# Optimization experiments

Measured on AMD Instinct MI355X. Metric: run time of the kernel, lower is better.

The kernel has to match this reference:

```python
import math
import jax, jax.numpy as jnp
from jax import lax
import numpy as np

D_MODEL = 1024
BATCH = 2
SEQ = 8192
DEPTH = 2
DEC_BATCH = 32
DEC_SEQ = 4
PAST_LEN = 16384

N_MIXERS = 4
MIX_W = D_MODEL // N_MIXERS
N_HEADS_MIX = 4
HEAD_DIM = MIX_W // N_HEADS_MIX
DILATIONS = ((128, 1), (512, 4), (2048, 16))
MAX_WINDOW = max(w for w, _ in DILATIONS)
ATTN_BLOCK = 128
N_BUCKETS = 32
MAX_DISTANCE = MAX_WINDOW
MLSTM_CHUNK = 128
HGRN_CHUNK = 16
MLP_CHUNK = 128
D_FF = 4 * D_MODEL
EPS = 1e-6
NEG = -1e30
LB_FLOOR = 1e-30

SPLIT_SIZES = (MIX_W, MIX_W, MIX_W,
               MIX_W, MIX_W, MIX_W, MIX_W, N_HEADS_MIX, N_HEADS_MIX,
               MIX_W, MIX_W,
               MIX_W, MIX_W, MIX_W, MIX_W)
D_IN = sum(SPLIT_SIZES)
SPLIT_POINTS = tuple(int(c) for c in np.cumsum(SPLIT_SIZES)[:-1])


def rmsnorm(x, g):
    xf = x.astype(jnp.float32)
    y = xf * lax.rsqrt(jnp.mean(xf * xf, axis=-1, keepdims=True) + EPS)
    return (y * g.astype(jnp.float32)).astype(x.dtype)


def headnorm(h, g):
    return rmsnorm(h, g.reshape(N_HEADS_MIX, HEAD_DIM))


def rel_bucket(dist):
    max_exact = N_BUCKETS // 2
    d = jnp.maximum(dist, 1).astype(jnp.float32)
    large = max_exact + (jnp.log(d / max_exact) / math.log(MAX_DISTANCE / max_exact)
                         * (N_BUCKETS - max_exact)).astype(jnp.int32)
    large = jnp.clip(large, max_exact, N_BUCKETS - 1)
    return jnp.where(dist < max_exact, dist, large)


def _to_chunks(a, L):
    B, T, H = a.shape[:3]
    a = a.astype(jnp.float32).reshape((B, T // L, L, H) + a.shape[3:])
    return jnp.moveaxis(a, (1, 3), (0, 2))


def _from_chunks(a):
    nc, B, H, L = a.shape[:4]
    a = jnp.moveaxis(a, (0, 2), (1, 3))
    return a.reshape((B, nc * L, H) + a.shape[4:])


def dilated_window_attention(q, k, v, k_past, v_past, rel_bias):
    B, T, H, dh = q.shape
    P = k_past.shape[1]
    pad = MAX_WINDOW - P
    f32 = jnp.float32
    zeros = jnp.zeros((B, pad, H, dh), f32)
    kp = jnp.concatenate([zeros, k_past.astype(f32), k.astype(f32)], axis=1)
    vp = jnp.concatenate([zeros, v_past.astype(f32), v.astype(f32)], axis=1)
    qf = q.astype(f32) * (HEAD_DIM ** -0.5)
    qb = ATTN_BLOCK if T % ATTN_BLOCK == 0 else T
    nb = T // qb
    patterns = []
    for w, d in DILATIONS:
        offs = jnp.arange(w // d + 1, dtype=jnp.int32) * d
        bias = rel_bias[rel_bucket(offs)].T.astype(f32)
        patterns.append((offs, bias))

    def block(s):
        qblk = lax.dynamic_slice_in_dim(qf, s, qb, axis=1)
        qpos = MAX_WINDOW + s + jnp.arange(qb, dtype=jnp.int32)
        lses, outs = [], []
        for offs, bias in patterns:
            idx = qpos[:, None] - offs[None, :]
            kg = jnp.take(kp, idx, axis=1, mode='clip')
            vg = jnp.take(vp, idx, axis=1, mode='clip')
            logits = jnp.einsum('bqhd,bqjhd->bhqj', qblk, kg) + bias[None, :, None, :]
            logits = jnp.where((idx >= pad)[None, None], logits, NEG)
            m = jnp.max(logits, axis=-1, keepdims=True)
            p = jnp.exp(logits - m)
            den = jnp.sum(p, axis=-1)
            o = jnp.einsum('bhqj,bqjhd->bqhd', p, vg) / jnp.transpose(den, (0, 2, 1))[..., None]
            lses.append(jnp.transpose(m[..., 0] + jnp.log(den), (0, 2, 1)))
            outs.append(o)
        wts = jax.nn.softmax(jnp.stack(lses, 0), axis=0)
        return jnp.einsum('pbqh,pbqhd->bqhd', wts, jnp.stack(outs, 0))

    out = lax.map(block, jnp.arange(nb, dtype=jnp.int32) * qb)
    return jnp.moveaxis(out, 0, 1).reshape(B, T, H, dh)


def mlstm_chunkwise(q, k, v, i_pre, log_f, C0, n0, m0):
    B, T, H, dh = q.shape
    L = MLSTM_CHUNK if T % MLSTM_CHUNK == 0 else T
    qc, kc, vc = _to_chunks(q, L), _to_chunks(k, L) * (dh ** -0.5), _to_chunks(v, L)
    ic, fc = _to_chunks(i_pre, L), _to_chunks(log_f, L)
    causal = jnp.tril(jnp.ones((L, L), bool))

    def step(carry, xs):
        C, n, m = carry
        qt, kt, vt, it, ft = xs
        b = jnp.cumsum(ft, axis=-1)
        D = jnp.where(causal, b[..., :, None] - b[..., None, :] + it[..., None, :], NEG)
        g = b + m[..., None]
        m_t = jnp.maximum(g, jnp.max(D, axis=-1))
        Dexp = jnp.exp(D - m_t[..., None])
        gexp = jnp.exp(g - m_t)
        S = jnp.einsum('bhtd,bhsd->bhts', qt, kt) * Dexp
        num = jnp.einsum('bhts,bhsd->bhtd', S, vt) + gexp[..., None] * jnp.einsum('bhvk,bhtk->bhtv', C, qt)
        nq = jnp.sum(S, axis=-1) + gexp * jnp.einsum('bhk,bhtk->bht', n, qt)
        h = num / jnp.maximum(jnp.abs(nq), jnp.exp(-m_t))[..., None]
        m_new = m_t[..., -1]
        wk = jnp.exp(b[..., -1:] - b + it - m_new[..., None])
        dc = jnp.exp(b[..., -1] + m - m_new)
        C_new = dc[..., None, None] * C + jnp.einsum('bhs,bhsv,bhsk->bhvk', wk, vt, kt)
        n_new = dc[..., None] * n + jnp.einsum('bhs,bhsk->bhk', wk, kt)
        return (C_new, n_new, m_new), h

    f32 = jnp.float32
    (C, n, m), h = lax.scan(step, (C0.astype(f32), n0.astype(f32), m0.astype(f32)), (qc, kc, vc, ic, fc))
    return _from_chunks(h), C, n, m


def hgrn2_chunkwise(q, log_f, k, v, S0):
    B, T, H, dk = q.shape
    L = HGRN_CHUNK if T % HGRN_CHUNK == 0 else T
    qc, fc, kc, vc = _to_chunks(q, L), _to_chunks(log_f, L), _to_chunks(k, L), _to_chunks(v, L)
    causal = jnp.tril(jnp.ones((L, L), bool))

    def step(S, xs):
        qt, ft, kt, vt = xs
        b = jnp.cumsum(ft, axis=2)
        diff = jnp.where(causal[..., None], b[:, :, :, None, :] - b[:, :, None, :, :], NEG)
        A = jnp.einsum('bhtd,bhsd,bhtsd->bhts', qt, kt, jnp.exp(diff))
        o = jnp.einsum('bhts,bhsv->bhtv', A, vt) + jnp.einsum('bhtd,bhdv->bhtv', qt * jnp.exp(b), S)
        bL = b[:, :, -1:, :]
        S_new = jnp.exp(bL[:, :, 0, :])[..., None] * S + jnp.einsum('bhsd,bhsv->bhdv', kt * jnp.exp(bL - b), vt)
        return S_new, o

    S, o = lax.scan(step, S0.astype(jnp.float32), (qc, fc, kc, vc))
    return _from_chunks(o), S


def chunk_spatial_gate(u, v, w_s, b_s):
    B, T, H, c = v.shape
    nc = -(-T // MLP_CHUNK)
    Tp = nc * MLP_CHUNK
    vp = jnp.pad(v, ((0, 0), (0, Tp - T), (0, 0), (0, 0))).reshape(B, nc, MLP_CHUNK, H, c)
    w = jnp.where(jnp.tril(jnp.ones((MLP_CHUNK, MLP_CHUNK), bool)), w_s, 0)
    s = jnp.einsum('hts,bnshc->bnthc', w, vp) + b_s.T[None, None, :, :, None]
    return u * s.reshape(B, Tp, H, c)[:, :T]


def layer(x, k_past, v_past, C0, n0, m0, S0, keep,
          w_in, w_out, g_attn, g_mlp, w_up, w_down, b_i, b_f, g_mlstm, g_cv, w_s, b_s, lb, g_hgrn, rel_bias):
    B, T, _ = x.shape
    H, dh = N_HEADS_MIX, HEAD_DIM
    f32 = jnp.float32
    z = rmsnorm(x, g_attn) @ w_in
    aq, ak, av, bq, bk, bv, bo, bi, bf, cu, cv, dq, df, di, dg = jnp.split(z, SPLIT_POINTS, axis=-1)
    heads = lambda a: a.reshape(B, T, H, dh)
    ka, va = heads(ak), heads(av)
    out_a = dilated_window_attention(heads(aq), ka, va, k_past, v_past, rel_bias).reshape(B, T, MIX_W)
    k_keep = jnp.concatenate([k_past.astype(ka.dtype), ka], axis=1)[:, -keep:]
    v_keep = jnp.concatenate([v_past.astype(va.dtype), va], axis=1)[:, -keep:]
    i_pre = bi.astype(f32) + b_i.astype(f32)
    log_fb = jax.nn.log_sigmoid(bf.astype(f32) + b_f.astype(f32))
    hb, C1, n1, m1 = mlstm_chunkwise(heads(bq), heads(bk), heads(bv), i_pre, log_fb, C0, n0, m0)
    out_b = jax.nn.sigmoid(bo.astype(f32)) * headnorm(hb, g_mlstm).reshape(B, T, MIX_W)
    v_rows = heads(rmsnorm(jax.nn.gelu(cv), g_cv))
    out_c = chunk_spatial_gate(heads(jax.nn.gelu(cu)), v_rows, w_s, b_s).reshape(B, T, MIX_W)
    lbf = lb.astype(f32)
    dff = df.astype(f32)
    log_fd = jnp.logaddexp(jnp.log(jnp.maximum(lbf, LB_FLOOR)), jnp.log1p(-lbf) + jax.nn.log_sigmoid(dff))
    kd = (1.0 - lbf) * jax.nn.sigmoid(-dff)
    hd, S1 = hgrn2_chunkwise(heads(dq), heads(log_fd), heads(kd), heads(di), S0)
    out_d = headnorm(hd, g_hgrn).reshape(B, T, MIX_W) * jax.nn.silu(dg.astype(f32))
    mix = jnp.concatenate([out_a.astype(x.dtype), out_b.astype(x.dtype),
                           out_c.astype(x.dtype), out_d.astype(x.dtype)], axis=-1)
    x = x + mix @ w_out
    hm = rmsnorm(x, g_mlp) @ w_up
    x = x + jnp.square(jax.nn.relu(hm)) @ w_down
    return x, k_keep, v_keep, C1, n1, m1, S1, v_rows


def setup_inputs(seed: int = 0) -> dict:
    key = jax.random.key(seed)
    ks = jax.random.split(key, 24)
    H, dh = N_HEADS_MIX, HEAD_DIM
    wb = min(MAX_WINDOW, PAST_LEN)
    nrm = lambda k, shape, s: jax.random.normal(k, shape, jnp.float32) * s
    b_f = jnp.broadcast_to(jnp.linspace(3.0, 6.0, H, dtype=jnp.float32), (DEPTH, H)) + nrm(ks[14], (DEPTH, H), 0.1)
    return {
        'x_prompt': nrm(ks[0], (BATCH, SEQ, D_MODEL), 1.0),
        'x_sample': nrm(ks[1], (DEC_BATCH, DEC_SEQ, D_MODEL), 1.0),
        'cache_k_win': nrm(ks[2], (DEPTH, DEC_BATCH, wb, H, dh), 1.0),
        'cache_v_win': nrm(ks[3], (DEPTH, DEC_BATCH, wb, H, dh), 1.0),
        'state_mlstm_C': nrm(ks[4], (DEPTH, DEC_BATCH, H, dh, dh), 0.1),
        'state_mlstm_n': nrm(ks[5], (DEPTH, DEC_BATCH, H, dh), 0.1),
        'state_mlstm_m': nrm(ks[6], (DEPTH, DEC_BATCH, H), 1.0),
        'state_hgrn_S': nrm(ks[7], (DEPTH, DEC_BATCH, H, dh, dh), 0.5),
        'rel_bias': nrm(ks[8], (N_BUCKETS, H), 0.5),
        'w_in': nrm(ks[9], (DEPTH, D_MODEL, D_IN), D_MODEL ** -0.5),
        'w_out': nrm(ks[10], (DEPTH, D_MODEL, D_MODEL), D_MODEL ** -0.5),
        'g_attn': 1.0 + nrm(ks[11], (DEPTH, D_MODEL), 0.01),
        'g_mlp': 1.0 + nrm(ks[12], (DEPTH, D_MODEL), 0.01),
        'w_up': nrm(ks[13], (DEPTH, D_MODEL, D_FF), D_MODEL ** -0.5),
        'w_down': nrm(ks[15], (DEPTH, D_FF, D_MODEL), D_FF ** -0.5),
        'b_i': nrm(ks[16], (DEPTH, H), 0.1),
        'b_f': b_f,
        'g_mlstm': 1.0 + nrm(ks[17], (DEPTH, MIX_W), 0.01),
        'g_cv': 1.0 + nrm(ks[18], (DEPTH, MIX_W), 0.01),
        'w_s': nrm(ks[19], (DEPTH, H, MLP_CHUNK, MLP_CHUNK), MLP_CHUNK ** -0.5),
        'b_s': 1.0 + nrm(ks[20], (DEPTH, H, MLP_CHUNK), 0.01),
        'hgrn_lb': nrm(ks[21], (DEPTH, MIX_W), 0.5),
        'g_hgrn': 1.0 + nrm(ks[22], (DEPTH, MIX_W), 0.01),
        'g_final': 1.0 + nrm(ks[23], (D_MODEL,), 0.01),
    }


def reference(x_prompt, x_sample, cache_k_win, cache_v_win, state_mlstm_C, state_mlstm_n, state_mlstm_m,
              state_hgrn_S, rel_bias, w_in, w_out, g_attn, g_mlp, w_up, w_down, b_i, b_f, g_mlstm, g_cv,
              w_s, b_s, hgrn_lb, g_hgrn, g_final):
    f32 = jnp.float32
# ... rest of the reference not shown
```

## Files before the change

### kernel.hip

```cpp
#include <hip/hip_runtime.h>
#include <hip/hip_cooperative_groups.h>
#include <cstdio>
#include <cstdint>
namespace cg = cooperative_groups;

namespace pg8 {
#define PG8_LAS __attribute__((address_space(3)))
typedef unsigned short bf16_t;
typedef short bf16x8 __attribute__((ext_vector_type(8)));
typedef float f32x4 __attribute__((ext_vector_type(4)));
typedef unsigned u32x4 __attribute__((ext_vector_type(4)));
constexpr int BM = 256, BK = 64, HALF = 128, HTB = HALF * BK * 2  , STAGE_BYTES = 8 * HTB, NXCD = 8, WGM = 8;

__host__ __device__ __forceinline__ int lds_byte(int r, int c) { const int st = (r >> 4) * 2 + (c >> 5), rr = r & 15, cc = c & 31, ob = rr * 64 + cc * 2; return st * 1024 + (ob ^ (((ob >> 9) & 1) << 5)); }
__host__ __device__ __forceinline__ void stage_rc(int b, int& R, int& C) { const int st = b / 1024, sb = b % 1024, swz = sb ^ (((sb >> 9) & 1) << 5); R = (st >> 1) * 16 + swz / 64; C = (st & 1) * 32 + (swz % 64) / 2; }
__host__ __device__ __forceinline__ int perm32(int rho) { const int n = rho >> 4, i = rho & 15; return 8 * (i >> 2) + 4 * n + (i & 3); }

struct Unit { int pm, pn; };
struct Gemm { const bf16_t* A; const bf16_t* Bt; int M, N, K; };

struct StaticOrder {
    int nM, nN, nwg, G, c;
    __host__ __device__ void init(int M, int N, int G_, int c_) { nM = M / BM; nN = N / BM; nwg = nM * nN; G = G_; c = c_; }
    __host__ __device__ bool next(int i, Unit& u) const {
        const long L = (long)i * G + c; if (L >= nwg) return false;
        int wgid = (int)L; { const int q = nwg / NXCD, r = nwg % NXCD, xcd = wgid % NXCD, off = wgid / NXCD; wgid = (xcd < r ? xcd * (q + 1) : r * (q + 1) + (xcd - r) * q) + off; }
        const int nig = WGM * nN, gid = wgid / nig, fm = gid * WGM, gsz = (nM - fm) < WGM ? (nM - fm) : WGM;
        u.pm = fm + ((wgid % nig) % gsz); u.pn = (wgid % nig) / gsz; return true;
    }
    __device__ __forceinline__ void a_ready(const Unit&) const {}
    __device__ __forceinline__ void done(const Unit&) const {}
};

template <class Epi, class Sched>
__device__ __forceinline__ void gemm_prestage(PG8_LAS unsigned char* lds, const Gemm g, const Sched& S, int tid_in) {
    int tid_ = tid_in; asm volatile("" : "+v"(tid_));
    const int tid = tid_, wid = __builtin_amdgcn_readfirstlane(tid >> 6);
    const int K = g.K;
    unsigned voffA[2], voffB[2];
#pragma unroll
    for (int i = 0; i < 2; ++i) { int R, C; stage_rc(tid * 16 + i * 8192, R, C); const int Rb = Epi::WIDE ? ((R >> 5) * 64 + perm32(R & 31)) : (Epi::PERM ? ((R & ~31) + perm32(R & 31)) : R);
        voffA[i] = (unsigned)(R * K + C) * 2u; voffB[i] = (unsigned)(Rb * K + C) * 2u; }
    const size_t hstep = (size_t)HALF * K * 2; const size_t hstepB = Epi::WIDE ? (size_t)32 * K * 2 : hstep; const size_t tstep = 2 * hstep;
    const unsigned ldsw = (unsigned)wid * 1024u;
    Unit cur; if (!S.next(0, cur)) return;
    const char* cA = (const char*)g.A + (size_t)cur.pm * tstep; const char* cB = (const char*)g.Bt + (size_t)cur.pn * tstep;
#define PG8_SA(b, h) (((b) * 2 + (h)) * HTB)
#define PG8_SB(b, h) ((4 + (b) * 2 + (h)) * HTB)
#define PG8_STAGE(bufoff, gbase, voff) do { _Pragma("unroll") for (int _i = 0; _i < 2; ++_i) \
        __builtin_amdgcn_global_load_lds((const unsigned*)((const char*)(gbase) + (voff)[_i]), (PG8_LAS unsigned*)(lds + (bufoff) + ldsw + _i * 8192), 16, 0, 0); } while (0)
    PG8_STAGE(PG8_SB(0, 0), cB, voffB); PG8_STAGE(PG8_SB(0, 1), cB + hstepB, voffB); PG8_STAGE(PG8_SA(0, 0), cA, voffA); PG8_STAGE(PG8_SA(0, 1), cA + hstep, voffA);
#undef PG8_SA
#undef PG8_SB
#undef PG8_STAGE
}
template <class Epi, class Sched, bool ALIGN_EPI = false, bool SP2 = false, bool PRE = false>
__device__ __forceinline__ void gemm_phase(PG8_LAS unsigned char* lds, const Gemm g, const Sched& S, const Epi& E, int tid_in) {
    int tid_ = tid_in; asm volatile("" : "+v"(tid_));
    const int tid = tid_, wid = __builtin_amdgcn_readfirstlane(tid >> 6), lane = tid & 63, wr = wid >> 2, wc = wid & 3, fr = lane & 15, fq = lane >> 4;
    const int K = g.K, nt = K / BK;
    unsigned voffA[2], voffB[2];
#pragma unroll
    for (int i = 0; i < 2; ++i) { int R, C; stage_rc(tid * 16 + i * 8192, R, C); const int Rb = Epi::WIDE ? ((R >> 5) * 64 + perm32(R & 31)) : (Epi::PERM ? ((R & ~31) + perm32(R & 31)) : R);
        voffA[i] = (unsigned)(R * K + C) * 2u; voffB[i] = (unsigned)(Rb * K + C) * 2u; }
    const size_t kstep = (size_t)(BK * 2);
    const size_t hstep = (size_t)HALF * K * 2;
    const size_t hstepB = Epi::WIDE ? (size_t)32 * K * 2 : hstep;
    const size_t tstep = 2 * hstep;
    const unsigned ldsw = (unsigned)wid * 1024u;
    const int aoff = lds_byte(wr * 64 + fr, fq * 8), boff = lds_byte(wc * 32 + fr, fq * 8);
#define PG8_SA(b, h) (((b) * 2 + (h)) * HTB)
#define PG8_SB(b, h) ((4 + (b) * 2 + (h)) * HTB)
#define PG8_STAGE(bufoff, gbase, voff) do { _Pragma("unroll") for (int _i = 0; _i < 2; ++_i) \
        __builtin_amdgcn_global_load_lds((const unsigned*)((const char*)(gbase) + (voff)[_i]), (PG8_LAS unsigned*)(lds + (bufoff) + ldsw + _i * 8192), 16, 0, 0); } while (0)
#define PG8_LDA(dst, b, h) do { _Pragma("unroll") for (int m = 0; m < 4; ++m) _Pragma("unroll") for (int k = 0; k < 2; ++k) dst[m][k] = *(const PG8_LAS bf16x8*)(lds + PG8_SA(b, h) + aoff + m * 2048 + k * 1024); } while (0)
#define PG8_LDB(dst, b, h) do { _Pragma("unroll") for (int n = 0; n < 2; ++n) _Pragma("unroll") for (int k = 0; k < 2; ++k) dst[n][k] = *(const PG8_LAS bf16x8*)(lds + PG8_SB(b, h) + boff + n * 2048 + k * 1024); } while (0)
#define PG8_MMA(ai, bj, At, Bt) do { __builtin_amdgcn_s_setprio(1); _Pragma("unroll") for (int m = 0; m < 4; ++m) _Pragma("unroll") for (int n = 0; n < 2; ++n) _Pragma("unroll") for (int k = 0; k < 2; ++k) \
        acc[ai][bj][m][n] = __builtin_amdgcn_mfma_f32_16x16x32_bf16(Bt[n][k], At[m][k], acc[ai][bj][m][n], 0, 0, 0); __builtin_amdgcn_s_setprio(0); } while (0)
#define PG8_WAIT_V(n) asm volatile("s_waitcnt vmcnt(" #n ")" ::: "memory")
#define PG8_WAIT_L(n) asm volatile("s_waitcnt lgkmcnt(" #n ")" ::: "memory")
#define PG8_BAR __builtin_amdgcn_s_barrier()
#define PG8_SCHED __builtin_amdgcn_sched_barrier(0)
    Unit cur, nxt; int ui = 0;
    if (!S.next(0, cur)) return;
    f32x4 acc[2][2][4][2];
#pragma unroll
    for (int a = 0; a < 2; ++a)
#pragma unroll
        for (int b = 0; b < 2; ++b)
#pragma unroll
            for (int m = 0; m < 4; ++m)
#pragma unroll
                for (int n = 0; n < 2; ++n) acc[a][b][m][n] = (f32x4){0.f, 0.f, 0.f, 0.f};
    bf16x8 At[4][2], B0[2][2], B1[2][2];
    const char* cA = (const char*)g.A + (size_t)cur.pm * tstep; const char* cB = (const char*)g.Bt + (size_t)cur.pn * tstep;
    S.a_ready(cur);
    if constexpr (SP2) {
        if constexpr (!PRE) { PG8_STAGE(PG8_SB(0, 0), cB, voffB); PG8_STAGE(PG8_SB(0, 1), cB + hstepB, voffB); PG8_STAGE(PG8_SA(0, 0), cA, voffA); PG8_STAGE(PG8_SA(0, 1), cA + hstep, voffA); }
        if (wr == 1) PG8_BAR;
        PG8_WAIT_V(2); PG8_BAR;
        PG8_STAGE(PG8_SB(1, 0), cB + kstep, voffB); PG8_STAGE(PG8_SA(1, 0), cA + kstep, voffA); PG8_STAGE(PG8_SB(1, 1), cB + hstepB + kstep, voffB);
        PG8_WAIT_V(6); PG8_BAR;
    } else {
        PG8_STAGE(PG8_SB(0, 0), cB, voffB); PG8_STAGE(PG8_SA(0, 0), cA, voffA); PG8_STAGE(PG8_SB(0, 1), cB + hstepB, voffB); PG8_STAGE(PG8_SA(0, 1), cA + hstep, voffA);
        if (wr == 1) PG8_BAR;
        PG8_WAIT_V(4); PG8_BAR;
        PG8_STAGE(PG8_SB(1, 0), cB + kstep, voffB); PG8_STAGE(PG8_SA(1, 0), cA + kstep, voffA); PG8_STAGE(PG8_SB(1, 1), cB + hstepB + kstep, voffB);
        PG8_WAIT_V(6); PG8_BAR;
    }
    for (;;) {
        const bool has_next = S.next(ui + 1, nxt);
        const char* nA = has_next ? (const char*)g.A + (size_t)nxt.pm * tstep : cA; const char* nB = has_next ? (const char*)g.Bt + (size_t)nxt.pn * tstep : cB;
        for (int t = 0; t < nt; t += 2) {
            const bool last = (t == nt - 2);
            const char* a1 = cA + (size_t)(t + 1) * kstep;
            const char* a2 = last ? nA : cA + (size_t)(t + 2) * kstep; const char* b2 = last ? nB : cB + (size_t)(t + 2) * kstep;
            const char* a3 = a2 + kstep; const char* b3 = b2 + kstep;
            if (last && has_next) S.a_ready(nxt);
            if constexpr (SP2) {
            PG8_LDB(B0, 0, 0); PG8_LDB(B1, 0, 1); PG8_SCHED; PG8_LDA(At, 0, 0); PG8_STAGE(PG8_SA(1, 1), a1 + hstep, voffA);
            PG8_WAIT_V(8); PG8_WAIT_L(0); PG8_BAR; PG8_MMA(0, 0, At, B0); PG8_MMA(0, 1, At, B1); PG8_BAR; PG8_SCHED;
            PG8_LDA(At, 0, 1); PG8_STAGE(PG8_SB(0, 0), b2, voffB); PG8_STAGE(PG8_SB(0, 1), b2 + hstepB, voffB); PG8_STAGE(PG8_SA(0, 0), a2, voffA);
            PG8_WAIT_V(8); PG8_WAIT_L(0); PG8_BAR; PG8_MMA(1, 0, At, B0); PG8_MMA(1, 1, At, B1); PG8_BAR; PG8_SCHED;
            PG8_LDB(B0, 1, 0); PG8_LDB(B1, 1, 1); PG8_SCHED; PG8_LDA(At, 1, 0); PG8_STAGE(PG8_SA(0, 1), a2 + hstep, voffA);
            PG8_WAIT_V(8); PG8_WAIT_L(0); PG8_BAR; PG8_MMA(0, 0, At, B0); PG8_MMA(0, 1, At, B1); PG8_BAR; PG8_SCHED;
            PG8_LDA(At, 1, 1); PG8_STAGE(PG8_SB(1, 0), b3, voffB); PG8_STAGE(PG8_SB(1, 1), b3 + hstepB, voffB); PG8_STAGE(PG8_SA(1, 0), a3, voffA);
            PG8_WAIT_V(8); PG8_WAIT_L(0); PG8_BAR; PG8_MMA(1, 0, At, B0); PG8_MMA(1, 1, At, B1); PG8_BAR; PG8_SCHED;
            } else {
            PG8_LDB(B0, 0, 0); PG8_SCHED; PG8_LDA(At, 0, 0); PG8_STAGE(PG8_SA(1, 1), a1 + hstep, voffA);
            PG8_WAIT_L(8); PG8_BAR; PG8_WAIT_L(0); PG8_MMA(0, 0, At, B0); PG8_BAR; PG8_SCHED;
            PG8_LDB(B1, 0, 1); PG8_STAGE(PG8_SB(0, 0), b2, voffB);
// ... 41 lines not shown
#undef PG8_BAR
#undef PG8_SCHED
}
}

#define LAS __attribute__((address_space(3)))
#define DEVI __device__ __forceinline__
typedef unsigned short bf16_t;
typedef float f32x4 __attribute__((ext_vector_type(4)));
typedef unsigned u32x4 __attribute__((ext_vector_type(4)));
typedef unsigned u32x2 __attribute__((ext_vector_type(2)));
typedef short bf16x8_t __attribute__((ext_vector_type(8)));

constexpr int DM = 1024, TSEQ = 8192, NPR = 16384  , NSR = 128  , NTOK = NPR + NSR, MPAD = 16640  ;
constexpr int DIN = 3336, NZ = 3584, FF = 4096, NH = 4, DH = 64, NLAYER = 2, WB = 2048, DECB = 32, DECT = 4;
constexpr float EPSN = 1e-6f, NEGV = -1e30f;
constexpr int ZC_AQ = 0, ZC_AK = 256, ZC_AV = 512, ZC_BQ = 768, ZC_BK = 1024, ZC_BV = 1280, ZC_BO = 1536, ZC_CU = 1792, ZC_CV = 2048, ZC_DQ = 2304, ZC_DF = 2560, ZC_DI = 2816, ZC_DG = 3072;
constexpr int SRC_GATE = 1792, ZC_GI = 3328, ZC_GF = 3332;
enum { I_XP = 0, I_XS, I_CK, I_CV, I_MC, I_MN, I_MM, I_HS, I_RB, I_WIN, I_WOUT, I_GATTN, I_GMLP, I_WUP, I_WDN, I_BI, I_BF, I_GML, I_GCV, I_WS, I_BS, I_LB, I_GHG, I_GFIN, N_IN };
constexpr size_t O_YP = 0, O_YS = O_YP + (size_t)NPR * DM, O_KWP = O_YS + (size_t)NSR * DM, O_VWP = O_KWP + (size_t)NLAYER * 2 * WB * 256, O_KWS = O_VWP + (size_t)NLAYER * 2 * WB * 256,
                 O_VWS = O_KWS + (size_t)NLAYER * DECB * WB * 256, O_CP = O_VWS + (size_t)NLAYER * DECB * WB * 256, O_NP = O_CP + (size_t)NLAYER * 2 * NH * 4096, O_MP = O_NP + (size_t)NLAYER * 2 * NH * 64,
                 O_CS = O_MP + (size_t)NLAYER * 2 * NH, O_NS = O_CS + (size_t)NLAYER * DECB * NH * 4096, O_MS = O_NS + (size_t)NLAYER * DECB * NH * 64, O_SP = O_MS + (size_t)NLAYER * DECB * NH,
                 O_SS = O_SP + (size_t)NLAYER * 2 * NH * 4096, O_CVS = O_SS + (size_t)NLAYER * DECB * NH * 4096, O_END = O_CVS + (size_t)NLAYER * DECB * DECT * 256;
constexpr size_t MiB = 1u << 20;
constexpr size_t WS_CTL = 0, CTL_ZERO_BYTES = 64 * 1024;
constexpr size_t WS_WIN = 1 * MiB, WS_WOUT = 15 * MiB, WS_WUP = 19 * MiB, WS_WDN = 35 * MiB;
constexpr size_t WS_XN = 51 * MiB;
constexpr size_t WS_SMALL = 84 * MiB;
constexpr size_t WS_Z = 86 * MiB, WS_MIX = 200 * MiB, WS_H = WS_Z;
constexpr size_t WS_X1 = 233 * MiB, WS_X2 = 298 * MiB;
constexpr size_t WS_MU = 363 * MiB, WS_MCS = 372 * MiB, WS_HU = 381 * MiB, WS_HSS = 390 * MiB, WS_END = 399 * MiB;
static_assert(WS_Z + (size_t)MPAD * NZ * 2 <= WS_MIX && WS_MIX + (size_t)MPAD * DM * 2 <= WS_X1 && WS_H + (size_t)MPAD * FF * 2 <= WS_X1, "ws map");
static_assert(WS_WIN + 2 * (size_t)NZ * DM * 2 <= WS_WOUT && WS_XN + (size_t)MPAD * DM * 2 <= WS_SMALL, "ws map 2");
constexpr size_t SM_SSQ = 0, SM_BT = 1280 * 1024;
constexpr int NCHUNK = 64, NITEM_REC = 2 * NH * NCHUNK;
constexpr size_t REC_N_OFF = (size_t)NITEM_REC * 4096 * 4, REC_M_OFF = REC_N_OFF + (size_t)NITEM_REC * 64 * 4, REC_B_OFF = REC_M_OFF + (size_t)NITEM_REC * 4;
static_assert(REC_B_OFF + NITEM_REC * 4 <= 9 * MiB, "rec scratch");

constexpr int LDS_BYTES = 148480, NTHREADS = 512, EPI_STG = 131072;
#ifndef REP_ATT
#define REP_ATT 1
#endif
#ifndef REP_GMLP
#define REP_GMLP 1
#endif
#ifndef REP_STATE
#define REP_STATE 1
#endif
#ifndef REP_OUT
#define REP_OUT 1
#endif
#ifndef REP_COPY
#define REP_COPY 1
#endif
#ifndef REP_SATT
#define REP_SATT 1
#endif
#ifndef REP_SREC
#define REP_SREC 1
#endif


struct Params { const float* in[N_IN]; float* out; unsigned char* ws; int ph_lo, ph_hi; };

DEVI float bf2f(unsigned v) { return __uint_as_float(v << 16); }
DEVI unsigned pk2(float lo, float hi) { unsigned r; asm("v_cvt_pk_bf16_f32 %0, %1, %2" : "=v"(r) : "v"(lo), "v"(hi)); return r; }
// ... 117 lines not shown
    static constexpr bool PERM = false, WIDE = false, AFTER_DRAIN = false;
    const bf16_t* base; bf16_t* out; float* ssq; LAS unsigned char* stg;
    __device__ __forceinline__ void operator()(const pg8::f32x4 (&acc)[2][2][4][2], const pg8::Unit& u, int wr, int wc, int fr, int fq) const {
        const int lane = fr + 16 * fq, rr = lane >> 3, sg = lane & 7;
        LAS unsigned char* my = stg + (wr * 4 + wc) * 2048;
        const int rbase = u.pm * 256 + wr * 64, cb = u.pn * 256 + wc * 32 + 4 * sg;
        u32x2 pre[4][2][2];
#define RN_LOAD(G) do { _Pragma("unroll") for (int k = 0; k < 2; ++k) _Pragma("unroll") for (int bj = 0; bj < 2; ++bj) \
            pre[(G) & 3][k][bj] = *(const u32x2*)(base + (size_t)(rbase + ((G) >> 2) * 128 + ((G) & 3) * 16 + rr + 8 * k) * DM + cb + bj * 128); } while (0)
        RN_LOAD(0); RN_LOAD(1); RN_LOAD(2); RN_LOAD(3);
        __builtin_amdgcn_sched_barrier(0);
#pragma unroll
        for (int G = 0; G < 8; ++G) {
            const int ai = G >> 2, m = G & 3; float ss[2] = {0.f, 0.f};
#pragma unroll
            for (int bj = 0; bj < 2; ++bj) {
#pragma unroll
                for (int n = 0; n < 2; ++n) *(LAS pg8::f32x4*)(my + fr * 128 + (((n * 4 + fq) ^ (fr & 7)) * 16)) = acc[ai][bj][m][n];
#pragma unroll
                for (int k = 0; k < 2; ++k) { const int r = rr + 8 * k; const pg8::f32x4 v = *(const LAS pg8::f32x4*)(my + r * 128 + ((sg ^ (r & 7)) * 16));
                    const u32x2 pb = pre[G & 3][k][bj]; const pg8::f32x4 x = (pg8::f32x4){bflo(pb.x), bfhi(pb.x), bflo(pb.y), bfhi(pb.y)} + v; const size_t o = (size_t)(rbase + ai * 128 + m * 16 + r) * DM + cb + bj * 128;
                    { u32x2 xb; xb.x = pk2(x[0], x[1]); xb.y = pk2(x[2], x[3]); *(u32x2*)(out + o) = xb; } ss[k] += (x[0] * x[0] + x[1] * x[1]) + (x[2] * x[2] + x[3] * x[3]); }
            }
            if (G + 4 < 8) RN_LOAD(G + 4);
#pragma unroll
            for (int k = 0; k < 2; ++k) { const float s = sum8(ss[k]); if (sg == 0) ssq[(size_t)(rbase + ai * 128 + m * 16 + rr + 8 * k) * 16 + u.pn * 4 + wc] = s; }
        }
#undef RN_LOAD
    }
};

template <class E> DEVI void skinny_gemm(const Ctx& c, const bf16_t* A, const bf16_t* Bt, int N, int K, const E& epi) {
    const int lane = c.lane, fr = lane & 15, gq = lane >> 4, ngrp = N >> 6, total = ngrp * 8, kw = K >> 3;
    LAS float* red = (LAS float*)(c.lds + 32768);
    bf16x8_t a0[4], b0[4][4], a1[4], b1[4][4];
    const bf16_t* ap = A; const bf16_t* bp = Bt;
#define SK_PTRS(T) { const int ng_ = (T) % ngrp, mg_ = (T) / ngrp; ap = A + (size_t)(mg_ * 16 + fr) * K + c.wave * kw + 8 * gq; bp = Bt + (size_t)(ng_ * 64 + fr) * K + c.wave * kw + 8 * gq; }
#define SK_LOAD(AF, BF, KC) { _Pragma("unroll") for (int s4 = 0; s4 < 4; ++s4) { AF[s4] = *(const bf16x8_t*)(ap + (KC) + 32 * s4); _Pragma("unroll") for (int e = 0; e < 4; ++e) BF[s4][e] = *(const bf16x8_t*)(bp + (size_t)(16 * e) * K + (KC) + 32 * s4); } }
#define SK_MMA(AF, BF) { _Pragma("unroll") for (int s4 = 0; s4 < 4; ++s4) { _Pragma("unroll") for (int e = 0; e < 4; ++e) acc[e] = __builtin_amdgcn_mfma_f32_16x16x32_bf16(BF[s4][e], AF[s4], acc[e], 0, 0, 0); } }
    if (c.bid < total) { SK_PTRS(c.bid); SK_LOAD(a0, b0, 0); }
    for (int task = c.bid; task < total; task += c.G) {
        const int ng = task % ngrp, mg = task / ngrp;
        f32x4 acc[4];
#pragma unroll
        for (int e = 0; e < 4; ++e) acc[e] = (f32x4){0.f, 0.f, 0.f, 0.f};
#pragma unroll 1
        for (int kc = 0; kc < kw; kc += 256) {
            const bool h1 = kc + 128 < kw;
            if (h1) SK_LOAD(a1, b1, kc + 128);
            __builtin_amdgcn_sched_barrier(0);
            SK_MMA(a0, b0);
            __builtin_amdgcn_sched_barrier(0);
            if (h1) {
                if (kc + 256 < kw) SK_LOAD(a0, b0, kc + 256);
                __builtin_amdgcn_sched_barrier(0);
                SK_MMA(a1, b1);
                __builtin_amdgcn_sched_barrier(0);
            }
        }
        if (task + c.G < total) { SK_PTRS(task + c.G); SK_LOAD(a0, b0, 0); }
        __builtin_amdgcn_sched_barrier(0);
        __syncthreads();
#pragma unroll
        for (int e = 0; e < 4; ++e) *(LAS f32x4*)(red + ((c.wave * 4 + e) * 64 + lane) * 4) = acc[e];
        __syncthreads();
        { const int row = c.tid >> 5, cp = c.tid & 31, col = 2 * cp, e = col >> 4, g2 = (col >> 2) & 3, r = col & 3; float s0 = 0.f, s1 = 0.f;
#pragma unroll
// ... 7 lines not shown
#undef SK_MMA
    __syncthreads();
}
struct SkEpiResidualNorm {
    const bf16_t* base; bf16_t* out; float* ssq;
    DEVI float pair(int row, int col, float v0, float v1) const { const size_t o = (size_t)row * DM + col; const unsigned bb = *(const unsigned*)(base + o); const float x0 = bflo(bb) + v0, x1 = bfhi(bb) + v1; *(unsigned*)(out + o) = pk2(x0, x1); return x0 * x0 + x1 * x1; }
    DEVI void rowsum(int row, int slot, float s) const { ssq[(size_t)row * 16 + slot] = s; }
};
struct SkEpiRelu2 { bf16_t* H; const float* ssq;
    DEVI float pair(int row, int col, float v0, float v1) const { const float rs = row_rs(ssq, row); const float a = fmaxf(v0 * rs, 0.f), b = fmaxf(v1 * rs, 0.f); *(unsigned*)(H + (size_t)row * FF + col) = pk2(a * a, b * b); return 0.f; }
    DEVI void rowsum(int, int, float) const {}
};

DEVI void transpose_item(const float* W, int ldw, int src_col0, int K, bf16_t* WT, int dst_row0, LAS float* scr, int k0, int lane, const float* gk) {
    float wv[32];
#pragma unroll
    for (int i = 0; i < 32; ++i) wv[i] = __builtin_nontemporal_load(W + (size_t)(k0 + 2 * i + (lane >> 5)) * ldw + src_col0 + (lane & 31));
#pragma unroll
    for (int i = 0; i < 32; ++i) scr[(2 * i + (lane >> 5)) * 33 + (lane & 31)] = gk ? wv[i] * gk[k0 + 2 * i + (lane >> 5)] : wv[i];
    asm volatile("s_waitcnt lgkmcnt(0)" ::: "memory");
    const int c = lane & 7;
#pragma unroll
    for (int j = 0; j < 4; ++j) { const int n = (lane >> 3) + 8 * j; const LAS float* s = scr + (8 * c) * 33 + n;
        u32x4 o; o.x = pk2(s[0 * 33], s[1 * 33]); o.y = pk2(s[2 * 33], s[3 * 33]); o.z = pk2(s[4 * 33], s[5 * 33]); o.w = pk2(s[6 * 33], s[7 * 33]);
        *(u32x4*)(WT + (size_t)(dst_row0 + n) * K + k0 + 8 * c) = o; }
    asm volatile("s_waitcnt lgkmcnt(0)" ::: "memory");
}
DEVI int rel_bucket(int dist) {
    if (dist < 16) return dist;
    int large = 16 + (int)(log((double)dist / 16.0) / log(128.0) * 16.0);
    large = large < 16 ? 16 : (large > 31 ? 31 : large);
    return large;
}
DEVI void phase_prologue(const Ctx& c) {
    LAS float* scr = (LAS float*)(c.lds + c.wave * 16384);
    const int gw = c.bid * 8 + c.wave, NGW = c.G * 8;
    constexpr int NZS = 3328 + 32;
    constexpr int I_IN = 16 * (NZS / 32), I_OUT = 16 * 32, I_UP = 16 * (FF / 32), I_DN = 64 * 32, I_L = I_IN + I_OUT + I_UP + I_DN;
    for (int it = gw; it < NLAYER * I_L; it += NGW) {
        const int l = it / I_L; int r = it % I_L;
        if (r < I_IN) { const int kb = r / (NZS / 32), nb = r % (NZS / 32), n0 = nb * 32;
            transpose_item(c.in[I_WIN] + (size_t)l * DM * DIN, DIN, n0 == 3328 ? SRC_GATE : n0 + (n0 >= SRC_GATE ? 8 : 0), DM, (bf16_t*)(c.ws + WS_WIN) + (size_t)l * NZ * DM, n0, scr, kb * 64, c.lane, c.in[I_GATTN] + l * DM); continue; }
        r -= I_IN;
        if (r < I_OUT) { const int kb = r / 32, nb = r % 32; transpose_item(c.in[I_WOUT] + (size_t)l * DM * DM, DM, nb * 32, DM, (bf16_t*)(c.ws + WS_WOUT) + (size_t)l * DM * DM, nb * 32, scr, kb * 64, c.lane, nullptr); continue; }
        r -= I_OUT;
        if (r < I_UP) { const int kb = r / (FF / 32), nb = r % (FF / 32); transpose_item(c.in[I_WUP] + (size_t)l * DM * FF, FF, nb * 32, DM, (bf16_t*)(c.ws + WS_WUP) + (size_t)l * FF * DM, nb * 32, scr, kb * 64, c.lane, c.in[I_GMLP] + l * DM); continue; }
        r -= I_UP;
        { const int kb = r / 32, nb = r % 32; transpose_item(c.in[I_WDN] + (size_t)l * FF * DM, DM, nb * 32, FF, (bf16_t*)(c.ws + WS_WDN) + (size_t)l * DM * FF, nb * 32, scr, kb * 64, c.lane, nullptr); }
    }
    for (int idx = c.bid * NTHREADS + c.tid; idx < NLAYER * 224 * (DM / 8); idx += c.G * NTHREADS) { const int l = idx / (224 * (DM / 8)), r = idx % (224 * (DM / 8));
        *(u32x4*)((bf16_t*)(c.ws + WS_WIN) + (size_t)l * NZ * DM + (size_t)3360 * DM + (size_t)r * 8) = (u32x4){0u, 0u, 0u, 0u}; }
    for (int row0 = gw; row0 < NTOK; row0 += 3 * NGW) {
        f32x4 v[3][4];
#pragma unroll
        for (int r = 0; r < 3; ++r) { const int row = row0 + r * NGW < NTOK ? row0 + r * NGW : row0;
            const float* xr = (row < NPR) ? c.in[I_XP] + (size_t)row * DM : c.in[I_XS] + (size_t)(row - NPR) * DM;
#pragma unroll
            for (int j = 0; j < 4; ++j) v[r][j] = __builtin_nontemporal_load((const f32x4*)(xr + 256 * j + 4 * c.lane)); }
        __builtin_amdgcn_sched_barrier(0);
#pragma unroll
        for (int r = 0; r < 3; ++r) { const int row = row0 + r * NGW; if (row < NTOK) {
            float ss = 0.f; u32x2* xb = (u32x2*)(c.X2() + (size_t)row * DM);
#pragma unroll
            for (int j = 0; j < 4; ++j) { ss += (v[r][j][0] * v[r][j][0] + v[r][j][1] * v[r][j][1]) + (v[r][j][2] * v[r][j][2] + v[r][j][3] * v[r][j][3]);
                u32x2 w2; w2.x = pk2(v[r][j][0], v[r][j][1]); w2.y = pk2(v[r][j][2], v[r][j][3]); xb[64 * j + c.lane] = w2; }
            ss = wave_sum(ss);
            if (c.lane < 16) c.SSQ()[(size_t)row * 16 + c.lane] = c.lane == 0 ? ss : 0.f; } }
    }
    if (c.bid == 0) {
        for (int i = c.tid; i < 3 * 129 * 4; i += NTHREADS) { const int h = i & 3, j = (i >> 2) % 129, pat = (i >> 2) / 129; const int d = pat == 0 ? 1 : (pat == 1 ? 4 : 16);
            c.BT()[i] = c.in[I_RB][rel_bucket(j * d) * 4 + h]; }
    }
}

DEVI void attn_sample_qh(const Ctx& c, int layer, int b, int h, int t) {
    const bf16_t* Z = c.Z(); const int lane = c.lane, kg = lane >> 4, c4 = lane & 15;
    const size_t rbase = (size_t)(NPR + b * DECT);
    const size_t qrow = rbase + t;
    LAS float* pl = (LAS float*)(c.lds + c.wave * 1024);
    const u32x2 qu = *(const u32x2*)(Z + qrow * NZ + ZC_AQ + h * 64 + 4 * c4);
    const f32x4 q4 = (f32x4){bflo(qu.x), bfhi(qu.x), bflo(qu.y), bfhi(qu.y)};
    const float* bt = c.BT() + h;
// ... 904 lines not shown
        unsigned nloc = b.st[0], nx = b.st[1];
        if (nloc == 0u) { xcd_barrier_complete(bar, b.x, nloc, nx); b.st[0] = nloc; b.st[1] = nx; }
        const unsigned old = xb_add(&bar[XB_XSUB(b.x)], 1u);
        const unsigned gen = old / nloc;
        if (old + 1u == (gen + 1u) * nloc) {
            __builtin_amdgcn_fence(__ATOMIC_RELEASE, "agent");
            asm volatile("s_waitcnt vmcnt(0)" ::: "memory");
            const unsigned og = xb_add(&bar[XB_TOP], 1u);
            const unsigned tg = og / nx;
            if (og + 1u == (tg + 1u) * nx) xb_add(&bar[XB_TOPGEN], 1u);
            else XB_SPIN(xb_ld(&bar[XB_TOPGEN]) == tg, bar);
            __builtin_amdgcn_fence(__ATOMIC_ACQUIRE, "agent");
            xb_add(&bar[XB_XGEN(b.x)], 1u);
            asm volatile("s_waitcnt vmcnt(0)" ::: "memory");
        } else {
            XB_SPIN(xb_ld(&bar[XB_XGEN(b.x)]) == gen, bar);
            __builtin_amdgcn_fence(__ATOMIC_ACQUIRE, "agent");
            asm volatile("s_waitcnt vmcnt(0)" ::: "memory");
        }
    }
    __syncthreads();
}

constexpr int PH_PER_LAYER = 9;
DEVI Ctx make_ctx(const Params& p, unsigned char* lds_raw, int wave0) {
    int tid_ = wave0 * 64 + lane_opaque(); asm volatile("" : "+v"(tid_));
    const __attribute__((address_space(4))) Params* kp = (const __attribute__((address_space(4))) Params*)__builtin_amdgcn_kernarg_segment_ptr(); asm volatile("" : "+s"(kp));
    const __attribute__((address_space(4))) ParamsDev* kd = (const __attribute__((address_space(4))) ParamsDev*)kp; Ctx c; c.in.p = kd->in; c.out = (float*)kd->out; c.ws = (unsigned char*)kd->ws; c.lds = (LAS unsigned char*)lds_raw; c.tid = tid_; c.lane = c.tid & 63; c.wave = __builtin_amdgcn_readfirstlane(c.tid >> 6); c.G = gridDim.x; c.bid = blockIdx.x;
    return c;
}
template <int SUB> DEVI void run_sub(const Ctx& c, const Params& p, int layer, int qslot = 0) {
    const bf16_t* xin_p = c.X2(); const bf16_t* xin_s = c.X2() + (size_t)NPR * DM;
    if constexpr (SUB == 1) { pg8::Gemm g{c.X2(), (const bf16_t*)(c.ws + WS_WIN) + (size_t)layer * NZ * DM, MPAD, NZ, DM}; pg8::StaticOrder S; S.init(MPAD, NZ, c.G, c.bid);
        EpiRowScaleBf16<0> E{c.Z(), NZ, c.SSQ(), c.lds + EPI_STG}; pg8::gemm_phase<EpiRowScaleBf16<0>, pg8::StaticOrder, true, true>(c.lds, g, S, E, c.tid); }
    else if constexpr (SUB == 2) phase_mix_local(c, layer, qslot);
    else if constexpr (SUB == 3) phase_scan(c, layer);
    else if constexpr (SUB == 4) phase_mix_out(c, layer, qslot);
    else if constexpr (SUB == 5) { const bf16_t* wt = (const bf16_t*)(c.ws + WS_WOUT) + (size_t)layer * DM * DM;
        pg8::Gemm g{c.MIX(), wt, NPR, DM, DM}; pg8::StaticOrder S; S.init(NPR, DM, c.G, c.bid);
        pg8::gemm_prestage<EpiResidualNorm, pg8::StaticOrder>(c.lds, g, S, c.tid);
        { SkEpiResidualNorm se{xin_s, c.X1() + (size_t)NPR * DM, c.SSQ() + (size_t)NPR * 16}; skinny_gemm(c, c.MIX() + (size_t)NPR * DM, wt, DM, DM, se); }
        EpiResidualNorm E{xin_p, c.X1(), c.SSQ(), c.lds + EPI_STG}; pg8::gemm_phase<EpiResidualNorm, pg8::StaticOrder, true, true, true>(c.lds, g, S, E, c.tid); }
    else if constexpr (SUB == 7) { const bf16_t* wt = (const bf16_t*)(c.ws + WS_WUP) + (size_t)layer * FF * DM;
        pg8::Gemm g{c.X1(), wt, NPR, FF, DM}; pg8::StaticOrder S; S.init(NPR, FF, c.G, c.bid);
        pg8::gemm_prestage<EpiRowScaleBf16<1>, pg8::StaticOrder>(c.lds, g, S, c.tid);
        { SkEpiRelu2 se{c.Hb() + (size_t)NPR * FF, c.SSQ() + (size_t)NPR * 16}; skinny_gemm(c, c.X1() + (size_t)NPR * DM, wt, FF, DM, se); }
        EpiRowScaleBf16<1> E{c.Hb(), FF, c.SSQ(), c.lds + EPI_STG}; pg8::gemm_phase<EpiRowScaleBf16<1>, pg8::StaticOrder, true, true, true>(c.lds, g, S, E, c.tid); }
    else if constexpr (SUB == 8) { const bf16_t* wt = (const bf16_t*)(c.ws + WS_WDN) + (size_t)layer * DM * FF;
        pg8::Gemm g{c.Hb(), wt, NPR, DM, FF}; pg8::StaticOrder S; S.init(NPR, DM, c.G, c.bid);
        pg8::gemm_prestage<EpiResidualNorm, pg8::StaticOrder>(c.lds, g, S, c.tid);
        { SkEpiResidualNorm se{c.X1() + (size_t)NPR * DM, c.X2() + (size_t)NPR * DM, c.SSQ() + (size_t)NPR * 16}; skinny_gemm(c, c.Hb() + (size_t)NPR * FF, wt, DM, FF, se); }
        EpiResidualNorm E{c.X1(), c.X2(), c.SSQ(), c.lds + EPI_STG}; pg8::gemm_phase<EpiResidualNorm, pg8::StaticOrder, true, true, true>(c.lds, g, S, E, c.tid); }
    else if constexpr (SUB == 9) phase_prologue(c);
    else phase_final(c);
}
template <int SUB> __global__ void __launch_bounds__(NTHREADS, 2) k_sub(Params p, int layer) {
    extern __shared__ __attribute__((aligned(16))) unsigned char lds_raw[];
    const Ctx c = make_ctx(p, lds_raw, __builtin_amdgcn_readfirstlane((int)threadIdx.x >> 6));
    run_sub<SUB>(c, p, layer);
}
template <int SUB> static void launch_sub(const Params& p, int layer, int grid, hipStream_t stream) {
    static bool attr_set = false;
    if (!attr_set) { (void)hipFuncSetAttribute((const void*)k_sub<SUB>, hipFuncAttributeMaxDynamicSharedMemorySize, LDS_BYTES); attr_set = true; }
    hipLaunchKernelGGL(k_sub<SUB>, dim3(grid), dim3(NTHREADS), LDS_BYTES, stream, p, layer);
}

#ifndef REP_A
#define REP_A 1
#endif
#ifndef REP_B
#define REP_B 1
#endif
#ifndef REP_C
#define REP_C 1
#endif
#ifndef REP_D
#define REP_D 1
#endif
#ifndef REP_G1
#define REP_G1 1
#endif
#ifndef REP_G2
#define REP_G2 1
#endif
#ifndef REP_G3
// ... 67 lines not shown
```

Before: 1.335 ms.

## Defer layer-1 weight conversion into layer-0 input GEMM tail, drop GEMM prestaging

The prologue now converts only the layer-0 weights. Layer-1 weights are converted by the workgroups that sit idle during the final partial wave of the layer-0 input-projection GEMM, so that conversion overlaps with the GEMM's tail. The change also removes prestaging of the first GEMM tile before the skinny sample GEMM, moving the skinny reduction scratch to LDS offset 0, which gives up overlap of those loads. Correctness depends on layer-1 weights finishing conversion before they are used in layer 1.

```diff
diff --git a/kernel.hip b/kernel.hip
--- a/kernel.hip
+++ b/kernel.hip
@@ -32,29 +32,7 @@
     __device__ __forceinline__ void done(const Unit&) const {}
 };
 
-template <class Epi, class Sched>
-__device__ __forceinline__ void gemm_prestage(PG8_LAS unsigned char* lds, const Gemm g, const Sched& S, int tid_in) {
-    int tid_ = tid_in; asm volatile("" : "+v"(tid_));
-    const int tid = tid_, wid = __builtin_amdgcn_readfirstlane(tid >> 6);
-    const int K = g.K;
-    unsigned voffA[2], voffB[2];
-#pragma unroll
-    for (int i = 0; i < 2; ++i) { int R, C; stage_rc(tid * 16 + i * 8192, R, C); const int Rb = Epi::WIDE ? ((R >> 5) * 64 + perm32(R & 31)) : (Epi::PERM ? ((R & ~31) + perm32(R & 31)) : R);
-        voffA[i] = (unsigned)(R * K + C) * 2u; voffB[i] = (unsigned)(Rb * K + C) * 2u; }
-    const size_t hstep = (size_t)HALF * K * 2; const size_t hstepB = Epi::WIDE ? (size_t)32 * K * 2 : hstep; const size_t tstep = 2 * hstep;
-    const unsigned ldsw = (unsigned)wid * 1024u;
-    Unit cur; if (!S.next(0, cur)) return;
-    const char* cA = (const char*)g.A + (size_t)cur.pm * tstep; const char* cB = (const char*)g.Bt + (size_t)cur.pn * tstep;
-#define PG8_SA(b, h) (((b) * 2 + (h)) * HTB)
-#define PG8_SB(b, h) ((4 + (b) * 2 + (h)) * HTB)
-#define PG8_STAGE(bufoff, gbase, voff) do { _Pragma("unroll") for (int _i = 0; _i < 2; ++_i) \
-        __builtin_amdgcn_global_load_lds((const unsigned*)((const char*)(gbase) + (voff)[_i]), (PG8_LAS unsigned*)(lds + (bufoff) + ldsw + _i * 8192), 16, 0, 0); } while (0)
-    PG8_STAGE(PG8_SB(0, 0), cB, voffB); PG8_STAGE(PG8_SB(0, 1), cB + hstepB, voffB); PG8_STAGE(PG8_SA(0, 0), cA, voffA); PG8_STAGE(PG8_SA(0, 1), cA + hstep, voffA);
-#undef PG8_SA
-#undef PG8_SB
-#undef PG8_STAGE
-}
-template <class Epi, class Sched, bool ALIGN_EPI = false, bool SP2 = false, bool PRE = false>
+template <class Epi, class Sched, bool ALIGN_EPI = false, bool SP2 = false>
 __device__ __forceinline__ void gemm_phase(PG8_LAS unsigned char* lds, const Gemm g, const Sched& S, const Epi& E, int tid_in) {
     int tid_ = tid_in; asm volatile("" : "+v"(tid_));
     const int tid = tid_, wid = __builtin_amdgcn_readfirstlane(tid >> 6), lane = tid & 63, wr = wid >> 2, wc = wid & 3, fr = lane & 15, fq = lane >> 4;
@@ -96,7 +74,7 @@
     const char* cA = (const char*)g.A + (size_t)cur.pm * tstep; const char* cB = (const char*)g.Bt + (size_t)cur.pn * tstep;
     S.a_ready(cur);
     if constexpr (SP2) {
-        if constexpr (!PRE) { PG8_STAGE(PG8_SB(0, 0), cB, voffB); PG8_STAGE(PG8_SB(0, 1), cB + hstepB, voffB); PG8_STAGE(PG8_SA(0, 0), cA, voffA); PG8_STAGE(PG8_SA(0, 1), cA + hstep, voffA); }
+        PG8_STAGE(PG8_SB(0, 0), cB, voffB); PG8_STAGE(PG8_SB(0, 1), cB + hstepB, voffB); PG8_STAGE(PG8_SA(0, 0), cA, voffA); PG8_STAGE(PG8_SA(0, 1), cA + hstep, voffA);
         if (wr == 1) PG8_BAR;
         PG8_WAIT_V(2); PG8_BAR;
         PG8_STAGE(PG8_SB(1, 0), cB + kstep, voffB); PG8_STAGE(PG8_SA(1, 0), cA + kstep, voffA); PG8_STAGE(PG8_SB(1, 1), cB + hstepB + kstep, voffB);
@@ -204,6 +182,7 @@
 constexpr size_t WS_MU = 363 * MiB, WS_MCS = 372 * MiB, WS_HU = 381 * MiB, WS_HSS = 390 * MiB, WS_END = 399 * MiB;
 static_assert(WS_Z + (size_t)MPAD * NZ * 2 <= WS_MIX && WS_MIX + (size_t)MPAD * DM * 2 <= WS_X1 && WS_H + (size_t)MPAD * FF * 2 <= WS_X1, "ws map");
 static_assert(WS_WIN + 2 * (size_t)NZ * DM * 2 <= WS_WOUT && WS_XN + (size_t)MPAD * DM * 2 <= WS_SMALL, "ws map 2");
+constexpr int CONV_ITEMS_PER_LAYER = 16 * ((3328 + 32) / 32) + 16 * 32 + 16 * (4096 / 32) + 64 * 32;
 constexpr size_t SM_SSQ = 0, SM_BT = 1280 * 1024;
 constexpr int NCHUNK = 64, NITEM_REC = 2 * NH * NCHUNK;
 constexpr size_t REC_N_OFF = (size_t)NITEM_REC * 4096 * 4, REC_M_OFF = REC_N_OFF + (size_t)NITEM_REC * 64 * 4, REC_B_OFF = REC_M_OFF + (size_t)NITEM_REC * 4;
@@ -387,7 +366,7 @@
 
 template <class E> DEVI void skinny_gemm(const Ctx& c, const bf16_t* A, const bf16_t* Bt, int N, int K, const E& epi) {
     const int lane = c.lane, fr = lane & 15, gq = lane >> 4, ngrp = N >> 6, total = ngrp * 8, kw = K >> 3;
-    LAS float* red = (LAS float*)(c.lds + 32768);
+    LAS float* red = (LAS float*)c.lds;
     bf16x8_t a0[4], b0[4][4], a1[4], b1[4][4];
     const bf16_t* ap = A; const bf16_t* bp = Bt;
 #define SK_PTRS(T) { const int ng_ = (T) % ngrp, mg_ = (T) / ngrp; ap = A + (size_t)(mg_ * 16 + fr) * K + c.wave * kw + 8 * gq; bp = Bt + (size_t)(ng_ * 64 + fr) * K + c.wave * kw + 8 * gq; }
@@ -461,12 +440,12 @@
     large = large < 16 ? 16 : (large > 31 ? 31 : large);
     return large;
 }
-DEVI void phase_prologue(const Ctx& c) {
+DEVI void convert_weights(const Ctx& c, int it0, int it1, int wi, int nw) {
     LAS float* scr = (LAS float*)(c.lds + c.wave * 16384);
-    const int gw = c.bid * 8 + c.wave, NGW = c.G * 8;
     constexpr int NZS = 3328 + 32;
     constexpr int I_IN = 16 * (NZS / 32), I_OUT = 16 * 32, I_UP = 16 * (FF / 32), I_DN = 64 * 32, I_L = I_IN + I_OUT + I_UP + I_DN;
-    for (int it = gw; it < NLAYER * I_L; it += NGW) {
+    static_assert(I_L == CONV_ITEMS_PER_LAYER, "conversion item count");
+    for (int it = it0 + wi; it < it1; it += nw) {
         const int l = it / I_L; int r = it % I_L;
         if (r < I_IN) { const int kb = r / (NZS / 32), nb = r % (NZS / 32), n0 = nb * 32;
             transpose_item(c.in[I_WIN] + (size_t)l * DM * DIN, DIN, n0 == 3328 ? SRC_GATE : n0 + (n0 >= SRC_GATE ? 8 : 0), DM, (bf16_t*)(c.ws + WS_WIN) + (size_t)l * NZ * DM, n0, scr, kb * 64, c.lane, c.in[I_GATTN] + l * DM); continue; }
@@ -477,6 +456,10 @@
         r -= I_UP;
         { const int kb = r / 32, nb = r % 32; transpose_item(c.in[I_WDN] + (size_t)l * FF * DM, DM, nb * 32, FF, (bf16_t*)(c.ws + WS_WDN) + (size_t)l * DM * FF, nb * 32, scr, kb * 64, c.lane, nullptr); }
     }
+}
+DEVI void phase_prologue(const Ctx& c) {
+    const int gw = c.bid * 8 + c.wave, NGW = c.G * 8;
+    convert_weights(c, 0, CONV_ITEMS_PER_LAYER, gw, NGW);
     for (int idx = c.bid * NTHREADS + c.tid; idx < NLAYER * 224 * (DM / 8); idx += c.G * NTHREADS) { const int l = idx / (224 * (DM / 8)), r = idx % (224 * (DM / 8));
         *(u32x4*)((bf16_t*)(c.ws + WS_WIN) + (size_t)l * NZ * DM + (size_t)3360 * DM + (size_t)r * 8) = (u32x4){0u, 0u, 0u, 0u}; }
     for (int row0 = gw; row0 < NTOK; row0 += 3 * NGW) {
@@ -1447,25 +1430,26 @@
 template <int SUB> DEVI void run_sub(const Ctx& c, const Params& p, int layer, int qslot = 0) {
     const bf16_t* xin_p = c.X2(); const bf16_t* xin_s = c.X2() + (size_t)NPR * DM;
     if constexpr (SUB == 1) { pg8::Gemm g{c.X2(), (const bf16_t*)(c.ws + WS_WIN) + (size_t)layer * NZ * DM, MPAD, NZ, DM}; pg8::StaticOrder S; S.init(MPAD, NZ, c.G, c.bid);
-        EpiRowScaleBf16<0> E{c.Z(), NZ, c.SSQ(), c.lds + EPI_STG}; pg8::gemm_phase<EpiRowScaleBf16<0>, pg8::StaticOrder, true, true>(c.lds, g, S, E, c.tid); }
+        EpiRowScaleBf16<0> E{c.Z(), NZ, c.SSQ(), c.lds + EPI_STG}; pg8::gemm_phase<EpiRowScaleBf16<0>, pg8::StaticOrder, true, true>(c.lds, g, S, E, c.tid);
+        if (layer == 0) {
+            const int nwg = (MPAD / 256) * (NZ / 256), full = nwg % c.G;
+            if (full != 0 && c.bid >= full) convert_weights(c, CONV_ITEMS_PER_LAYER, 2 * CONV_ITEMS_PER_LAYER, (c.bid - full) * 8 + c.wave, (c.G - full) * 8);
+            else if (full == 0) convert_weights(c, CONV_ITEMS_PER_LAYER, 2 * CONV_ITEMS_PER_LAYER, c.bid * 8 + c.wave, c.G * 8); } }
     else if constexpr (SUB == 2) phase_mix_local(c, layer, qslot);
     else if constexpr (SUB == 3) phase_scan(c, layer);
     else if constexpr (SUB == 4) phase_mix_out(c, layer, qslot);
     else if constexpr (SUB == 5) { const bf16_t* wt = (const bf16_t*)(c.ws + WS_WOUT) + (size_t)layer * DM * DM;
+        { SkEpiResidualNorm se{xin_s, c.X1() + (size_t)NPR * DM, c.SSQ() + (size_t)NPR * 16}; skinny_gemm(c, c.MIX() + (size_t)NPR * DM, wt, DM, DM, se); }
         pg8::Gemm g{c.MIX(), wt, NPR, DM, DM}; pg8::StaticOrder S; S.init(NPR, DM, c.G, c.bid);
-        pg8::gemm_prestage<EpiResidualNorm, pg8::StaticOrder>(c.lds, g, S, c.tid);
-        { SkEpiResidualNorm se{xin_s, c.X1() + (size_t)NPR * DM, c.SSQ() + (size_t)NPR * 16}; skinny_gemm(c, c.MIX() + (size_t)NPR * DM, wt, DM, DM, se); }
-        EpiResidualNorm E{xin_p, c.X1(), c.SSQ(), c.lds + EPI_STG}; pg8::gemm_phase<EpiResidualNorm, pg8::StaticOrder, true, true, true>(c.lds, g, S, E, c.tid); }
+        EpiResidualNorm E{xin_p, c.X1(), c.SSQ(), c.lds + EPI_STG}; pg8::gemm_phase<EpiResidualNorm, pg8::StaticOrder, true, true>(c.lds, g, S, E, c.tid); }
     else if constexpr (SUB == 7) { const bf16_t* wt = (const bf16_t*)(c.ws + WS_WUP) + (size_t)layer * FF * DM;
+        { SkEpiRelu2 se{c.Hb() + (size_t)NPR * FF, c.SSQ() + (size_t)NPR * 16}; skinny_gemm(c, c.X1() + (size_t)NPR * DM, wt, FF, DM, se); }
         pg8::Gemm g{c.X1(), wt, NPR, FF, DM}; pg8::StaticOrder S; S.init(NPR, FF, c.G, c.bid);
-        pg8::gemm_prestage<EpiRowScaleBf16<1>, pg8::StaticOrder>(c.lds, g, S, c.tid);
-        { SkEpiRelu2 se{c.Hb() + (size_t)NPR * FF, c.SSQ() + (size_t)NPR * 16}; skinny_gemm(c, c.X1() + (size_t)NPR * DM, wt, FF, DM, se); }
-        EpiRowScaleBf16<1> E{c.Hb(), FF, c.SSQ(), c.lds + EPI_STG}; pg8::gemm_phase<EpiRowScaleBf16<1>, pg8::StaticOrder, true, true, true>(c.lds, g, S, E, c.tid); }
+        EpiRowScaleBf16<1> E{c.Hb(), FF, c.SSQ(), c.lds + EPI_STG}; pg8::gemm_phase<EpiRowScaleBf16<1>, pg8::StaticOrder, true, true>(c.lds, g, S, E, c.tid); }
     else if constexpr (SUB == 8) { const bf16_t* wt = (const bf16_t*)(c.ws + WS_WDN) + (size_t)layer * DM * FF;
+        { SkEpiResidualNorm se{c.X1() + (size_t)NPR * DM, c.X2() + (size_t)NPR * DM, c.SSQ() + (size_t)NPR * 16}; skinny_gemm(c, c.Hb() + (size_t)NPR * FF, wt, DM, FF, se); }
         pg8::Gemm g{c.Hb(), wt, NPR, DM, FF}; pg8::StaticOrder S; S.init(NPR, DM, c.G, c.bid);
-        pg8::gemm_prestage<EpiResidualNorm, pg8::StaticOrder>(c.lds, g, S, c.tid);
-        { SkEpiResidualNorm se{c.X1() + (size_t)NPR * DM, c.X2() + (size_t)NPR * DM, c.SSQ() + (size_t)NPR * 16}; skinny_gemm(c, c.Hb() + (size_t)NPR * FF, wt, DM, FF, se); }
-        EpiResidualNorm E{c.X1(), c.X2(), c.SSQ(), c.lds + EPI_STG}; pg8::gemm_phase<EpiResidualNorm, pg8::StaticOrder, true, true, true>(c.lds, g, S, E, c.tid); }
+        EpiResidualNorm E{c.X1(), c.X2(), c.SSQ(), c.lds + EPI_STG}; pg8::gemm_phase<EpiResidualNorm, pg8::StaticOrder, true, true>(c.lds, g, S, E, c.tid); }
     else if constexpr (SUB == 9) phase_prologue(c);
     else phase_final(c);
 }
```

New measurement: 1.330 ms, median of 2. About the same (-0.4%).
